# Kernel optimization log

Hardware: AMD Instinct MI355X
Metric: run time of the kernel (lower is better)

The kernel has to match this reference:

```python
"""One hybrid decoder layer with parallel head groups (Hymba-style integration).

The normalised residual stream feeds ONE combined input projection whose columns are
partitioned between two head groups:
  * group A (8 heads x 64): native sparse attention (compressed-block, gathered top-k
    selected-block and sliding-window branches, own K/V per branch, sigmoid gates),
  * group B (512 channels = 8 channel groups x 64): short gated convolution
    y = B * conv_w3(C * h),
and each group has its own SiLU gate path (Mamba-style widening). The gated group
outputs are concatenated and mapped back by ONE output projection, then added to x.

Inputs : x (BATCH, SEQ, D_MODEL) float32; every weight carries a leading DEPTH axis.
Output : (BATCH, SEQ, D_MODEL).
"""
import jax, jax.numpy as jnp
from jax import lax
import numpy as np

D_MODEL = 1024
BATCH = 8
SEQ = 4096
DEPTH = 1

D_MIX = D_MODEL
HEAD_DIM = 64
NSA_HEADS = 8
NSA_KV_HEADS = 2
NSA_GROUP = NSA_HEADS // NSA_KV_HEADS
D_NSA = NSA_HEADS * HEAD_DIM
D_KV = NSA_KV_HEADS * HEAD_DIM
D_CONV = D_MIX - D_NSA
CONV_WIDTH = 3
N_BRANCH = 3
ROPE_THETA = 500000.0
ROT_DIM = HEAD_DIM // 4
CMP_LEN = 32
CMP_STRIDE = 16
CMP_HIDDEN = 2 * HEAD_DIM
SEL_BLOCK = 64
SEL_TOPK = 16
WINDOW = 512
Q_BLOCK = 64
EPS = 1e-6
NEG_INF = -1e30
FORCE_SCORE = 1e9
SPLIT_SIZES = (D_NSA, 6 * D_KV, N_BRANCH * NSA_HEADS, D_NSA, D_CONV, D_CONV, D_CONV, D_CONV)
D_IN = sum(SPLIT_SIZES)
SPLIT_POINTS = tuple(int(v) for v in np.cumsum(SPLIT_SIZES)[:-1])


def rms_norm(x, w):
    xf = x.astype(jnp.float32)
    xf = xf * lax.rsqrt(jnp.mean(xf * xf, axis=-1, keepdims=True) + EPS)
    return (xf * w.astype(jnp.float32)).astype(x.dtype)


def apply_rope(x, pos):
    inv_freq = ROPE_THETA ** (-jnp.arange(0, ROT_DIM, 2, dtype=jnp.float32) / ROT_DIM)
    ang = pos.astype(jnp.float32)[:, None] * inv_freq[None, :]
    cos = jnp.cos(ang)[:, None, :]
    sin = jnp.sin(ang)[:, None, :]
    xr = x[..., :ROT_DIM].astype(jnp.float32)
    x1, x2 = xr[..., :ROT_DIM // 2], xr[..., ROT_DIM // 2:]
    rot = jnp.concatenate([x1 * cos - x2 * sin, x2 * cos + x1 * sin], axis=-1)
    return jnp.concatenate([rot.astype(x.dtype), x[..., ROT_DIM:]], axis=-1)


def masked_softmax(s, mask):
    p = jax.nn.softmax(jnp.where(mask, s, NEG_INF), axis=-1)
    return jnp.where(mask, p, 0.0)


def compress_blocks(kv, pos_emb, w1, b1, w2):
    B_, S_, G_, dh = kv.shape
    halves = kv.reshape(B_, S_ // CMP_STRIDE, CMP_STRIDE, G_, dh)
    blocks = jnp.concatenate([halves[:, :-1], halves[:, 1:]], axis=2)
    blocks = blocks + pos_emb[None, None, :, None, :]
    nc = blocks.shape[1]
    flat = jnp.moveaxis(blocks, 3, 2).reshape(B_, nc, G_, CMP_LEN * dh)
    hid = jax.nn.silu(jnp.einsum('bcgf,fh->bcgh', flat, w1) + b1)
    return jnp.einsum('bcgh,hd->bcgd', hid, w2)


def cmp_sel_overlap(nc, ns):
    cs = jnp.arange(nc) * CMP_STRIDE
    ce = cs + CMP_LEN
    ss = jnp.arange(ns) * SEL_BLOCK
    se = ss + SEL_BLOCK
    ov = jnp.clip(jnp.minimum(ce[:, None], se[None, :]) - jnp.maximum(cs[:, None], ss[None, :]), 0)
    return ov.astype(jnp.float32) / CMP_LEN


def hybrid_layer(x, norm_w, w_in, q_norm_w, k_norm_w, cmp_k_pos, cmp_k_w1, cmp_k_b1, cmp_k_w2,
                 cmp_v_pos, cmp_v_w1, cmp_v_b1, cmp_v_w2, conv_w, conv_b, w_out):
    B_, S_, _ = x.shape
    G, R, dh = NSA_KV_HEADS, NSA_GROUP, HEAD_DIM
    nc = S_ // CMP_STRIDE - 1
    ns = S_ // SEL_BLOCK
    n_sel = min(SEL_TOPK, ns)
    nqb = S_ // Q_BLOCK

    h = rms_norm(x, norm_w)
    proj = jnp.einsum('bsd,de->bse', h, w_in)
    q, kv_all, gate_logits, nsa_z, cv_h, cv_b, cv_c, cv_z = jnp.split(proj, SPLIT_POINTS, axis=-1)

    pos = jnp.arange(S_)
    q = apply_rope(rms_norm(q.reshape(B_, S_, NSA_HEADS, dh), q_norm_w), pos)
    k_c, v_c, k_s, v_s, k_w, v_w = [t.reshape(B_, S_, G, dh) for t in jnp.split(kv_all, 6, axis=-1)]
    cmp_end = jnp.arange(nc) * CMP_STRIDE + (CMP_LEN - 1)
    k_c = apply_rope(rms_norm(compress_blocks(k_c, cmp_k_pos, cmp_k_w1, cmp_k_b1, cmp_k_w2),
                              k_norm_w[0]), cmp_end)
    v_c = compress_blocks(v_c, cmp_v_pos, cmp_v_w1, cmp_v_b1, cmp_v_w2)
    k_s = apply_rope(rms_norm(k_s, k_norm_w[1]), pos)
    k_w = apply_rope(rms_norm(k_w, k_norm_w[2]), pos)
    k_sel_blk = k_s.reshape(B_, ns, SEL_BLOCK, G, dh).transpose(0, 3, 1, 2, 4)
    v_sel_blk = v_s.reshape(B_, ns, SEL_BLOCK, G, dh).transpose(0, 3, 1, 2, 4)
    pad = ((0, 0), (WINDOW, 0), (0, 0), (0, 0))
    k_w_pad = jnp.pad(k_w, pad)
    v_w_pad = jnp.pad(v_w, pad)
    overlap = cmp_sel_overlap(nc, ns)
    scale = HEAD_DIM ** -0.5
    b_ix = jnp.arange(B_)[:, None, None, None]
    g_ix = jnp.arange(G)[None, :, None, None]
    blk = jnp.arange(ns)
    tok_in_blk = jnp.arange(SEL_BLOCK)
    win_off = jnp.arange(Q_BLOCK + WINDOW)

    def query_block(args):
        qb, i = args
        t = i * Q_BLOCK + jnp.arange(Q_BLOCK)
        s_c = jnp.einsum('bgqrd,bcgd->bgqrc', qb, k_c).astype(jnp.float32) * scale
        p_c = masked_softmax(s_c, (cmp_end[None, :] <= t[:, None])[None, None, :, None, :])
        o_cmp = jnp.einsum('bgqrc,bcgd->bgqrd', p_c.astype(v_c.dtype), v_c)
        imp = jnp.einsum('bgqrc,cn->bgqn', p_c, overlap)
        cur = t[:, None] // SEL_BLOCK
        forced = (blk[None, :] == 0) | (blk[None, :] == cur) | (blk[None, :] == cur - 1)
        visible = blk[None, :] * SEL_BLOCK <= t[:, None]
        imp = jnp.where(forced, FORCE_SCORE, jnp.where(visible, imp, -1.0))
        _, idx = lax.top_k(imp, n_sel)
        k_g = k_sel_blk[b_ix, g_ix, idx]
        v_g = v_sel_blk[b_ix, g_ix, idx]
        s_s = jnp.einsum('bgqrd,bgqnld->bgqrnl', qb, k_g).astype(jnp.float32) * scale
        tok = idx[..., None] * SEL_BLOCK + tok_in_blk
        mask_s = tok <= t[None, None, :, None, None]
        n_tok = n_sel * SEL_BLOCK
        p_s = masked_softmax(s_s.reshape(B_, G, Q_BLOCK, R, n_tok),
                             mask_s.reshape(B_, G, Q_BLOCK, 1, n_tok))
        o_slc = jnp.einsum('bgqrm,bgqmd->bgqrd', p_s.astype(v_g.dtype),
                           v_g.reshape(B_, G, Q_BLOCK, n_tok, dh))
        start = i * Q_BLOCK
        k_wb = lax.dynamic_slice_in_dim(k_w_pad, start, Q_BLOCK + WINDOW, axis=1)
        v_wb = lax.dynamic_slice_in_dim(v_w_pad, start, Q_BLOCK + WINDOW, axis=1)
        key_pos = start - WINDOW + win_off
        mask_w = ((key_pos[None, :] <= t[:, None]) & (key_pos[None, :] > t[:, None] - WINDOW)
                  & (key_pos[None, :] >= 0))
        s_w = jnp.einsum('bgqrd,bkgd->bgqrk', qb, k_wb).astype(jnp.float32) * scale
        p_w = masked_softmax(s_w, mask_w[None, None, :, None, :])
        o_win = jnp.einsum('bgqrk,bkgd->bgqrd', p_w.astype(v_wb.dtype), v_wb)
        return o_cmp, o_slc, o_win

    q_blocks = q.reshape(B_, nqb, Q_BLOCK, G, R, dh).transpose(1, 0, 3, 2, 4, 5)
    o_cmp, o_slc, o_win = lax.map(query_block, (q_blocks, jnp.arange(nqb)))

    def unblock(o):
        return o.transpose(1, 0, 3, 2, 4, 5).reshape(B_, S_, NSA_HEADS, dh)

    gates = jax.nn.sigmoid(gate_logits.astype(jnp.float32)).astype(x.dtype)
    gates = gates.reshape(B_, S_, NSA_HEADS, N_BRANCH)
    o_nsa = (gates[..., 0:1] * unblock(o_cmp) + gates[..., 1:2] * unblock(o_slc)
             + gates[..., 2:3] * unblock(o_win))
    o_nsa = o_nsa.reshape(B_, S_, D_NSA) * jax.nn.silu(nsa_z)

    u = cv_c * cv_h
    conv = lax.conv_general_dilated(u, conv_w[:, None, :], window_strides=(1,),
                                    padding=[(CONV_WIDTH - 1, 0)],
                                    dimension_numbers=('NWC', 'WIO', 'NWC'),
                                    feature_group_count=D_CONV) + conv_b
    o_conv = cv_b * conv * jax.nn.silu(cv_z)

    mix = jnp.concatenate([o_nsa, o_conv], axis=-1)
    return x + jnp.einsum('bse,ed->bsd', mix, w_out)


def setup_inputs(seed: int = 0) -> dict:
    key = jax.random.key(seed)
    ks = jax.random.split(key, 17)
    L = DEPTH

    def nrm(k, shape, scale):
        return jax.random.normal(k, shape, jnp.float32) * scale

    f_in = CMP_LEN * HEAD_DIM
    return {
        "x": nrm(ks[0], (BATCH, SEQ, D_MODEL), 1.0),
        "norm_w": 1.0 + nrm(ks[1], (L, D_MODEL), 0.01),
        "w_in": nrm(ks[2], (L, D_MODEL, D_IN), D_MODEL ** -0.5),
        "q_norm_w": 1.0 + nrm(ks[3], (L, HEAD_DIM), 0.01),
        "k_norm_w": 1.0 + nrm(ks[4], (L, N_BRANCH, HEAD_DIM), 0.01),
        "cmp_k_pos": nrm(ks[5], (L, CMP_LEN, HEAD_DIM), 0.02),
        "cmp_k_w1": nrm(ks[6], (L, f_in, CMP_HIDDEN), f_in ** -0.5),
        "cmp_k_b1": nrm(ks[7], (L, CMP_HIDDEN), 0.01),
        "cmp_k_w2": nrm(ks[8], (L, CMP_HIDDEN, HEAD_DIM), CMP_HIDDEN ** -0.5),
        "cmp_v_pos": nrm(ks[9], (L, CMP_LEN, HEAD_DIM), 0.02),
        "cmp_v_w1": nrm(ks[10], (L, f_in, CMP_HIDDEN), f_in ** -0.5),
        "cmp_v_b1": nrm(ks[11], (L, CMP_HIDDEN), 0.01),
        "cmp_v_w2": nrm(ks[12], (L, CMP_HIDDEN, HEAD_DIM), CMP_HIDDEN ** -0.5),
        "conv_w": nrm(ks[13], (L, CONV_WIDTH, D_CONV), CONV_WIDTH ** -0.5),
        "conv_b": nrm(ks[14], (L, D_CONV), 0.01),
        "w_out": nrm(ks[15], (L, D_MIX, D_MODEL), D_MIX ** -0.5),
    }


def reference(x, norm_w, w_in, q_norm_w, k_norm_w, cmp_k_pos, cmp_k_w1, cmp_k_b1, cmp_k_w2,
              cmp_v_pos, cmp_v_w1, cmp_v_b1, cmp_v_w2, conv_w, conv_b, w_out):
    for l in range(DEPTH):
        x = hybrid_layer(x, norm_w[l], w_in[l], q_norm_w[l], k_norm_w[l], cmp_k_pos[l],
                         cmp_k_w1[l], cmp_k_b1[l], cmp_k_w2[l], cmp_v_pos[l], cmp_v_w1[l],
                         cmp_v_b1[l], cmp_v_w2[l], conv_w[l], conv_b[l], w_out[l])
    return x
```

## Files before the change

kernel.hip:

```cpp
#include <hip/hip_runtime.h>
#include <hip/hip_cooperative_groups.h>
#include <cstdio>
#include <cstdint>
namespace cg = cooperative_groups;

#ifndef FUSED
#define FUSED 1
#endif
#define REP0 1
#define REP1 1
#define REP2 1
#define REP3 1
#define REP4 1

#define DI __device__ __forceinline__
typedef unsigned short u16;
using bf16x8 = __attribute__((ext_vector_type(8))) short;
using s16x4 = __attribute__((ext_vector_type(4))) short;
using f32x4 = __attribute__((ext_vector_type(4))) float;
using f32x16 = __attribute__((ext_vector_type(16))) float;
using u32x4 = __attribute__((ext_vector_type(4))) unsigned;
using u32x2 = __attribute__((ext_vector_type(2))) unsigned;
typedef __bf16 bf2_t __attribute__((ext_vector_type(2)));
typedef float fl2_t __attribute__((ext_vector_type(2)));
// ... 99 lines not shown
    const int nn = i * 8 + (tid >> 6), kk = tid & 63;
    dst[(size_t)(nt * 64 + nn) * ldd + kt * 64 + kk] = f2bf(tile[kk * 65 + nn]);
  }
  __syncthreads();
}

__device__ void phase_prep(const Params& p, char* smem, int bid, int nb) {
  int tid_ = threadIdx.x; asm volatile("" : "+v"(tid_));
  const int tid = tid_, lane = tid & 63, wid = __builtin_amdgcn_readfirstlane(tid >> 6);
  constexpr int J_X = 1024, J_TW = 1024, J_TO = 256, J_T1 = 64, J_T2 = 2, J_CK = 16, J_ROPE = 64;
  constexpr int TOTAL = J_X + J_TW + J_TO + 2 * J_T1 + 2 * J_T2 + J_CK + J_ROPE;
  if (bid == 0 && tid < 8) ws_counter(p)[tid] = 0u;
  for (int j = bid; j < TOTAL; j += nb) {
    int jj = j;
    if (jj < J_X) {
      const int row0 = jj * 32 + wid * 4;
      float4 v[4][4]; float ss[4];
#pragma unroll
      for (int r = 0; r < 4; ++r) {
        const float4* xr = (const float4*)(p.x + (size_t)(row0 + r) * DM);
#pragma unroll
        for (int i = 0; i < 4; ++i) v[r][i] = xr[i * 64 + lane];
      }
#pragma unroll
      for (int r = 0; r < 4; ++r) {
        float a = 0.f;
#pragma unroll
        for (int i = 0; i < 4; ++i) a += v[r][i].x * v[r][i].x + v[r][i].y * v[r][i].y + v[r][i].z * v[r][i].z + v[r][i].w * v[r][i].w;
#pragma unroll
        for (int o = 32; o >= 1; o >>= 1) a += __shfl_xor(a, o);
        ss[r] = a;
      }
#pragma unroll
      for (int r = 0; r < 4; ++r) {
        if (lane == 0) ws_rs(p)[row0 + r] = rsqrtf(ss[r] * (1.0f / DM) + EPS);
#pragma unroll
        for (int i = 0; i < 4; ++i) {
          u32x2 o; o[0] = cvtpk(v[r][i].x, v[r][i].y); o[1] = cvtpk(v[r][i].z, v[r][i].w);
          const int rr_ = row0 + r;
          *(u32x2*)(ws_xb(p) + ((size_t)((rr_ >> 8) * 16 + i * 4 + (lane >> 4)) * 256 + (rr_ & 255)) * 64 + (lane & 15) * 4) = o;
        }
      }
      continue;
    }
    jj -= J_X;
    if (jj < J_TW) { transpose_tile(p.w_in, ws_winT(p), 1024, DIN, p.norm_w, jj & 15, jj >> 4, smem, LDK); continue; }
    jj -= J_TW;
    if (jj < J_TO) { transpose_tile(p.w_out, ws_woutT(p), 1024, 1024, nullptr, jj & 15, jj >> 4, smem, LDK); continue; }
    jj -= J_TO;
    if (jj < J_T1) { transpose_tile(p.ck_w1, ws_w1kT(p), 2048, 128, nullptr, jj & 31, jj >> 5, smem, 2048); continue; }
    jj -= J_T1;
    if (jj < J_T1) { transpose_tile(p.cv_w1, ws_w1vT(p), 2048, 128, nullptr, jj & 31, jj >> 5, smem, 2048); continue; }
    jj -= J_T1;
    if (jj < J_T2) { transpose_tile(p.ck_w2, ws_w2kT(p), 128, 64, nullptr, jj, 0, smem, 128); continue; }
    jj -= J_T2;
    if (jj < J_T2) { transpose_tile(p.cv_w2, ws_w2vT(p), 128, 64, nullptr, jj, 0, smem, 128); continue; }
    jj -= J_T2;
    if (jj < J_CK) {
      const int which = jj >> 3, chunk = jj & 7, hh = tid & 127, sub = tid >> 7;
      const float* pos = which ? p.cv_pos : p.ck_pos;
      const float* w1 = which ? p.cv_w1 : p.ck_w1;
      float acc = 0.f;
      const int f0 = chunk * 256 + sub * 64;
#pragma unroll 8
      for (int f = 0; f < 64; ++f) acc += pos[f0 + f] * w1[(size_t)(f0 + f) * 128 + hh];
      float* red = (float*)smem;
      red[sub * 128 + hh] = acc;
      __syncthreads();
      if (tid < 128) ws_ckpart(p)[(which * 8 + chunk) * 128 + tid] = red[tid] + red[128 + tid] + red[256 + tid] + red[384 + tid];
      __syncthreads();
      continue;
    }
    jj -= J_CK;
    {
      const int idx = jj * 512 + tid, pos = idx >> 3, fi = idx & 7;
      const float ang = (float)pos * c_invf[fi];
      float s, c; sincosf(ang, &s, &c);
      ws_rope(p)[idx * 2] = c; ws_rope(p)[idx * 2 + 1] = s;
    }
  }
}

DI int kimg_off(int row, int d) { return row * 64 + (((d >> 3) ^ ((row >> 1) & 7)) * 8) + (d & 7); }
DI int vimg_off(int d, int key) { return d * 64 + (((key >> 3) ^ ((d >> 1) & 7)) * 8) + ((((key >> 2) & 1) ^ ((d >> 4) & 1)) * 4) + (key & 3); }

constexpr int G_ASZ = 256 * 128, G_BSZ = 256 * 128, G_STAGE = G_ASZ + G_BSZ;
constexpr int G_ROPE = 2 * G_STAGE, G_RS = G_ROPE + 256 * 64;
static_assert(G_RS + 1024 <= SMEM_BYTES, "GEMM LDS layout exceeds the dynamic LDS size");
#define WAIT_VM(n) asm volatile("s_waitcnt vmcnt(" #n ")" ::: "memory")

template <int EPI>
__device__ void gemm_phase(const Params& p, char* smem, int bid, int nb) {
  constexpr int NT = EPI == 0 ? 16 : 4;
  constexpr int MT = 128;
  const u16* __restrict__ A = EPI == 0 ? ws_xb(p) : ws_mix(p);
  const u16* __restrict__ Bt = EPI == 0 ? ws_winT(p) : ws_woutT(p);
  int tid_ = threadIdx.x; asm volatile("" : "+v"(tid_));
  const int tid = tid_, lane = tid & 63, wid = __builtin_amdgcn_readfirstlane(tid >> 6), fr = lane & 15, fq = lane >> 4;
  const int wr = wid >> 2, wc = wid & 3;
  const bool xmap = (nb == 256);
  const int xcd = bid & 7, li = bid >> 3;
  const int ntiles = xmap ? (EPI == 0 ? 8 : 2) : (MT * NT - bid + nb - 1) / nb;
  auto tile_of = [&](int ti, int& m0, int& n0) {
    if (xmap) {
      const int sg = ti * 8 + xcd;
      if (EPI == 0) { m0 = ((sg >> 1) * 4 + (li >> 3)) * 256; n0 = ((sg & 1) * 8 + (li & 7)) * 256; }
      else { m0 = (sg * 8 + (li >> 2)) * 256; n0 = (li & 3) * 256; }
    } else { const int tile = bid + ti * nb; const int mt = tile / NT; m0 = mt * 256; n0 = (tile - mt * NT) * 256; }
  };
  const int nsteps = ntiles * 16;
  const unsigned lds0 = (unsigned)(uintptr_t)smem;
  const int gsw = (lane & 7) ^ ((wid & 1) * 4 + (lane >> 4));
  const int grow = wid * 8 + (lane >> 3);
  auto issue = [&](int step, int stage) {
    int m0, n0; tile_of(step >> 4, m0, n0);
    const int kt = step & 15;
    const u16* ag = EPI == 0 ? A + ((size_t)((m0 >> 8) * 16 + kt) * 256 + grow) * 64 + gsw * 8 : A + (size_t)(m0 + grow) * LDK + kt * 64 + gsw * 8;
    const size_t astep = EPI == 0 ? (size_t)64 * 64 : (size_t)64 * LDK;
    const int brow = EPI == 0 ? ((grow & ~31) | ((grow & 0x0C) << 1) | ((grow & 0x10) >> 2) | (grow & 3)) : grow;
    const u16* bg_ = Bt + (size_t)(n0 + brow) * LDK + kt * 64 + gsw * 8;
    const unsigned dst = (unsigned)__builtin_amdgcn_readfirstlane((int)(lds0 + stage * G_STAGE + wid * 1024));
#pragma unroll
    for (int i = 0; i < 4; ++i) glds16(ag + i * astep, dst + i * 8192);
#pragma unroll
    for (int i = 0; i < 4; ++i) glds16(bg_ + (size_t)i * 64 * LDK, dst + G_ASZ + i * 8192);
    if (EPI == 0 && kt == 8) {
      const int t0 = m0 & 4095;
      const unsigned sd = (unsigned)__builtin_amdgcn_readfirstlane((int)(lds0 + G_ROPE + wid * 1024));
      glds16(ws_rope(p) + (size_t)t0 * 16 + tid * 4, sd);
      glds16(ws_rope(p) + (size_t)t0 * 16 + (512 + tid) * 4, sd + 8192);
      if (wid == 0) glds16(ws_rs(p) + m0 + lane * 4, lds0 + G_RS);
    }
  };
  const int ca0 = ((fq ^ (fr >> 1)) * 16), ca1 = (((4 + fq) ^ (fr >> 1)) * 16);
  f32x4 acc[8][4];
#pragma unroll
  for (int m = 0; m < 8; ++m)
#pragma unroll
    for (int n = 0; n < 4; ++n) acc[m][n] = f32x4{0.f, 0.f, 0.f, 0.f};
  __syncthreads();
  if (nsteps > 0) issue(0, 0);
  for (int s = 0; s < nsteps; ++s) {
    WAIT_VM(0);
    __builtin_amdgcn_s_waitcnt(0x0F70);
    __builtin_amdgcn_s_barrier();
    if (s + 1 < nsteps) issue(s + 1, (s + 1) & 1);
    {
      const char* ab = smem + (s & 1) * G_STAGE + (wr * 128 + fr) * 128;
      const char* bb = smem + (s & 1) * G_STAGE + G_ASZ + (wc * 64 + fr) * 128;
#pragma unroll
      for (int ks = 0; ks < 2; ++ks) {
        bf16x8 af[8], bf[4];
        const int co = ks ? ca1 : ca0;
#pragma unroll
        for (int n = 0; n < 4; ++n) bf[n] = *(const bf16x8*)(bb + n * 16 * 128 + co);
#pragma unroll
        for (int m = 0; m < 8; ++m) af[m] = *(const bf16x8*)(ab + m * 16 * 128 + co);
#pragma unroll
        for (int m = 0; m < 8; ++m)
#pragma unroll
          for (int n = 0; n < 4; ++n) acc[m][n] = MFMA16(bf[n], af[m], acc[m][n]);
      }
    }
    if ((s & 15) != 15) continue;
    int m0, n0; tile_of(s >> 4, m0, n0);
    const int rbase = m0 + wr * 128;
    const int cb = n0 + wc * 64;
// ... 50 lines not shown
            for (int k = 0; k < 16; ++k) v[k] = v[k] * rr * w[k];
            const float4* rp = (const float4*)(smem + G_ROPE + lrow * 64);
            const float4 c01 = rp[0], c23 = rp[1], c45 = rp[2], c67 = rp[3];
            const float cc[8] = {c01.x, c01.z, c23.x, c23.z, c45.x, c45.z, c67.x, c67.z};
            const float sn[8] = {c01.y, c01.w, c23.y, c23.w, c45.y, c45.w, c67.y, c67.w};
#pragma unroll
            for (int e = 0; e < 8; ++e) {
              const float pr = __shfl_xor(v[e], 16);
              const float rot = (fq == 0) ? (v[e] * cc[e] - pr * sn[e]) : (v[e] * cc[e] + pr * sn[e]);
              v[e] = (fq < 2) ? rot : v[e];
            }
#pragma unroll
            for (int k = 0; k < 16; ++k) v[k] *= qs;
          }
          if (which == 3 || which == 5) {
            int lz = 0; asm volatile("" : "+v"(lz));
            u16* vt = (which == 3 ? ws_Vst(p) : ws_Vwt(p)) + (size_t)((b * 2 + g) * 64 + (t >> 6)) * 4096 + lz;
            const int fqx = fq + lz, key = (t & 63) + lz;
#pragma unroll
            for (int k = 0; k < 16; ++k) vt[vimg_off((k >> 3) * 32 + fqx * 8 + (k & 7), key)] = f2bf(v[k]);
          } else {
            u16* dst;
            if (seg < 8) dst = ws_Q(p) + ((size_t)((b * 2 + g) * 4096 + t) * 4 + (seg & 3)) * 64;
            else { u16* buf = which == 0 ? ws_kcraw(p) : which == 1 ? ws_vcraw(p) : which == 2 ? ws_Ks(p) : ws_Kw(p); dst = buf + ((size_t)(b * 2 + g) * 4096 + t) * 64; }
            const bool img = which >= 2;
#pragma unroll
            for (int n2 = 0; n2 < 2; ++n2) {
              u32x4 o;
#pragma unroll
              for (int e = 0; e < 4; ++e) o[e] = cvtpk(v[n2 * 8 + 2 * e], v[n2 * 8 + 2 * e + 1]);
              const int d0 = n2 * 32 + fq * 8;
              const int off = img ? (((d0 >> 3) ^ (((t & 63) >> 1) & 7)) * 8) : d0;
              *(u32x4*)(dst + off) = o;
            }
          }
          __builtin_amdgcn_sched_barrier(0);
        }
      } else {
#pragma unroll
        for (int m = 0; m < 8; ++m) {
          const size_t row = rbase + m * 16 + fr;
          const float r = *(const float*)(smem + G_RS + (wr * 128 + m * 16 + fr) * 4);
#pragma unroll
          for (int n2 = 0; n2 < 2; ++n2) {
            const int c8 = cb + n2 * 32 + fq * 8;
            if (c8 >= DIN) continue;
            float v[8];
#pragma unroll
            for (int e = 0; e < 8; ++e) v[e] = acc[m][n2 * 2 + (e >> 2)][e & 3] * r;
            if (c8 < 1304) {
              float4 o0, o1;
              o0.x = sigmoidf_(v[0]); o0.y = sigmoidf_(v[1]); o0.z = sigmoidf_(v[2]); o0.w = sigmoidf_(v[3]);
              o1.x = sigmoidf_(v[4]); o1.y = sigmoidf_(v[5]); o1.z = sigmoidf_(v[6]); o1.w = sigmoidf_(v[7]);
              float* gp = ws_gates(p) + row * 24 + (c8 - 1280);
              *(float4*)gp = o0; *(float4*)(gp + 4) = o1;
            } else if (c8 < 1816) {
              u32x4 o;
#pragma unroll
              for (int e = 0; e < 4; ++e) o[e] = cvtpk(siluf_(v[2 * e]), siluf_(v[2 * e + 1]));
              *(u32x4*)(ws_zs(p) + row * 512 + (c8 - 1304)) = o;
            } else {
              u32x4 o;
#pragma unroll
              for (int e = 0; e < 4; ++e) o[e] = cvtpk(v[2 * e], v[2 * e + 1]);
              *(u32x4*)(ws_cvb(p) + row * 2048 + (c8 - 1816)) = o;
            }
          }
          __builtin_amdgcn_sched_barrier(0);
        }
      }
    }
#pragma unroll
    for (int m = 0; m < 8; ++m)
#pragma unroll
      for (int n = 0; n < 4; ++n) acc[m][n] = f32x4{0.f, 0.f, 0.f, 0.f};
  }
}

__device__ void phase_cmp_conv(const Params& p, char* smem, int bid, int nb) {
  int tid_ = threadIdx.x; asm volatile("" : "+v"(tid_));
  const int tid = tid_, lane = tid & 63, wid = __builtin_amdgcn_readfirstlane(tid >> 6), fr = lane & 15, fq = lane >> 4;
  float* part = (float*)smem;
  char* hl = smem + 8 * 16 * 132 * 4;
  float* outl = (float*)(hl + 16 * 272);
  for (int job = bid; job < 512; job += nb) {
    const int which = job >> 8, rest = job & 255, bg = rest >> 4, ct = rest & 15;
    const u16* raw = (which ? ws_vcraw(p) : ws_kcraw(p)) + (size_t)bg * 4096 * 64;
    const u16* w1T = which ? ws_w1vT(p) : ws_w1kT(p);
    const u16* w2T = which ? ws_w2vT(p) : ws_w2kT(p);
    const float* b1 = which ? p.cv_b1 : p.ck_b1;
    f32x4 acc[8];
#pragma unroll
    for (int n = 0; n < 8; ++n) acc[n] = f32x4{0.f, 0.f, 0.f, 0.f};
    const int c = ct * 16 + fr;
#pragma unroll
    for (int k8 = 0; k8 < 8; ++k8) {
      const int ks = wid * 8 + k8;
      const int l = ks >> 1, d0 = (ks & 1) * 32 + fq * 8;
      int tt = c * 16 + l; tt = tt > 4095 ? 4095 : tt;
      const bf16x8 a = *(const bf16x8*)(raw + (size_t)tt * 64 + d0);
#pragma unroll
      for (int n = 0; n < 8; ++n) {
        const bf16x8 bb = *(const bf16x8*)(w1T + (size_t)(n * 16 + fr) * 2048 + ks * 32 + fq * 8);
        acc[n] = MFMA16(a, bb, acc[n]);
      }
    }
#pragma unroll
    for (int n = 0; n < 8; ++n)
#pragma unroll
      for (int j = 0; j < 4; ++j) part[(wid * 16 + fq * 4 + j) * 132 + n * 16 + fr] = acc[n][j];
    __syncthreads();
    {
      const int row = tid >> 5, c4 = (tid & 31) * 4;
      float4 sum = *(const float4*)(part + row * 132 + c4);
#pragma unroll
      for (int w = 1; w < 8; ++w) { const float4 v = *(const float4*)(part + (w * 16 + row) * 132 + c4); sum.x += v.x; sum.y += v.y; sum.z += v.z; sum.w += v.w; }
      float bias[4];
#pragma unroll
      for (int e = 0; e < 4; ++e) {
        float bsum = b1[c4 + e];
#pragma unroll
        for (int ch = 0; ch < 8; ++ch) bsum += ws_ckpart(p)[(which * 8 + ch) * 128 + c4 + e];
        bias[e] = bsum;
      }
      u32x2 o; o[0] = cvtpk(siluf_(sum.x + bias[0]), siluf_(sum.y + bias[1])); o[1] = cvtpk(siluf_(sum.z + bias[2]), siluf_(sum.w + bias[3]));
      *(u32x2*)(hl + row * 272 + c4 * 2) = o;
    }
    __syncthreads();
    if (wid < 4) {
      f32x4 o2 = f32x4{0.f, 0.f, 0.f, 0.f};
#pragma unroll
      for (int ks = 0; ks < 4; ++ks) {
        const bf16x8 a = *(const bf16x8*)(hl + fr * 272 + (ks * 32 + fq * 8) * 2);
        const bf16x8 bb = *(const bf16x8*)(w2T + (size_t)(wid * 16 + fr) * 128 + ks * 32 + fq * 8);
        o2 = MFMA16(a, bb, o2);
      }
#pragma unroll
      for (int j = 0; j < 4; ++j) outl[(fq * 4 + j) * 68 + wid * 16 + fr] = o2[j];
    }
    __syncthreads();
    if (tid < 256) {
      const int row = tid >> 4, d4 = (tid & 15) * 4;
      const int cc = ct * 16 + row;
      const float4 v = *(const float4*)(outl + row * 68 + d4);
      if (which == 0) {
        float ss = v.x * v.x + v.y * v.y + v.z * v.z + v.w * v.w;
        ss += __shfl_xor(ss, 1); ss += __shfl_xor(ss, 2); ss += __shfl_xor(ss, 4); ss += __shfl_xor(ss, 8);
        const float rr = rsqrtf(ss * (1.0f / 64.f) + EPS);
        float o[4] = {v.x * rr * p.k_norm_w[d4], v.y * rr * p.k_norm_w[d4 + 1], v.z * rr * p.k_norm_w[d4 + 2], v.w * rr * p.k_norm_w[d4 + 3]};
        if (d4 < 16) {
          int pos = cc * 16 + 31; pos = pos > 4095 ? 4095 : pos;
#pragma unroll
          for (int e = 0; e < 4; ++e) {
            const int d = d4 + e, dp = d ^ 8;
            const float pr = outl[row * 68 + dp] * rr * p.k_norm_w[dp];
            const float2 cs = *(const float2*)(ws_rope(p) + ((size_t)pos * 8 + (d & 7)) * 2);
            o[e] = (d < 8) ? (o[e] * cs.x - pr * cs.y) : (o[e] * cs.x + pr * cs.y);
          }
        }
        u32x2 ov; ov[0] = cvtpk(o[0], o[1]); ov[1] = cvtpk(o[2], o[3]);
        if (cc >= 255) { ov[0] = 0u; ov[1] = 0u; }
        *(u32x2*)(ws_Kc(p) + (size_t)(bg * 4 + (cc >> 6)) * 4096 + kimg_off(cc & 63, d4)) = ov;
      } else {
        const float z = (cc >= 255) ? 0.f : 1.f;
        u16* vt = ws_Vct(p) + (size_t)(bg * 4 + (cc >> 6)) * 4096;
        vt[vimg_off(d4 + 0, cc & 63)] = f2bf(v.x * z); vt[vimg_off(d4 + 1, cc & 63)] = f2bf(v.y * z);
        vt[vimg_off(d4 + 2, cc & 63)] = f2bf(v.z * z); vt[vimg_off(d4 + 3, cc & 63)] = f2bf(v.w * z);
      }
    }
    __syncthreads();
  }
  const int gw = bid * 8 + wid, nw = nb * 8;
  for (int chunk = gw; chunk < 2048; chunk += nw) {
    const int r0 = chunk * 16, t0 = r0 & 4095;
    const int ch = lane * 8;
    float cw0[8], cw1[8], cw2[8], cbv[8], u1[8], u2[8];
#pragma unroll
    for (int e = 0; e < 8; ++e) { cw0[e] = p.conv_w[ch + e]; cw1[e] = p.conv_w[512 + ch + e]; cw2[e] = p.conv_w[1024 + ch + e]; cbv[e] = p.conv_b[ch + e]; u1[e] = 0.f; u2[e] = 0.f; }
    if (t0 > 0) {
#pragma unroll
      for (int q = 0; q < 2; ++q) {
        const u16* rp = ws_cvb(p) + (size_t)(r0 - 2 + q) * 2048 + ch;
        const u32x4 hv = *(const u32x4*)(rp), cv = *(const u32x4*)(rp + 1024);
#pragma unroll
        for (int e = 0; e < 4; ++e) {
          const float ua = bflo(hv[e]) * bflo(cv[e]), ub = bfhi(hv[e]) * bfhi(cv[e]);
          if (q == 0) { u2[2 * e] = ua; u2[2 * e + 1] = ub; } else { u1[2 * e] = ua; u1[2 * e + 1] = ub; }
        }
      }
    }
#pragma unroll 4
    for (int rr = 0; rr < 16; ++rr) {
      const u16* rp = ws_cvb(p) + (size_t)(r0 + rr) * 2048 + ch;
      const u32x4 hv = *(const u32x4*)(rp), bv = *(const u32x4*)(rp + 512), cv = *(const u32x4*)(rp + 1024), zv = *(const u32x4*)(rp + 1536);
      u32x4 ov;
#pragma unroll
      for (int e = 0; e < 4; ++e) {
        const float ua = bflo(hv[e]) * bflo(cv[e]), ub = bfhi(hv[e]) * bfhi(cv[e]);
        const float ca = cw0[2 * e] * u2[2 * e] + cw1[2 * e] * u1[2 * e] + cw2[2 * e] * ua + cbv[2 * e];
        const float cbb = cw0[2 * e + 1] * u2[2 * e + 1] + cw1[2 * e + 1] * u1[2 * e + 1] + cw2[2 * e + 1] * ub + cbv[2 * e + 1];
        const float oa = bflo(bv[e]) * ca * siluf_(bflo(zv[e]));
        const float ob = bfhi(bv[e]) * cbb * siluf_(bfhi(zv[e]));
        ov[e] = cvtpk(oa, ob);
        u2[2 * e] = u1[2 * e]; u2[2 * e + 1] = u1[2 * e + 1]; u1[2 * e] = ua; u1[2 * e + 1] = ub;
      }
      *(u32x4*)(ws_mix(p) + (size_t)(r0 + rr) * LDK + 512 + ch) = ov;
    }
  }
}

constexpr int AT_NST = 5, AT_KB = 8192, AT_BUF = 16384;
constexpr int AT_F = AT_NST * AT_BUF, AT_IMPA = AT_F, AT_IMPB = AT_IMPA + 64 * 65 * 4, AT_VAL = AT_IMPA;
constexpr int AT_SELM = AT_F + 8 * 8192, AT_UNIT = AT_SELM + 512, AT_END = AT_UNIT + 16;
static_assert(AT_END <= SMEM_BYTES, "attention LDS layout exceeds the dynamic LDS size");

__device__ void phase_attn(const Params& p, char* smem, int bid, int nb, int rep) {
  int tid_ = threadIdx.x; asm volatile("" : "+v"(tid_));
  const int tid = tid_, lane = tid & 63, wid = __builtin_amdgcn_readfirstlane(tid >> 6), c32 = lane & 31, h = lane >> 5;
  const float NINF = -__builtin_inff();
  float* impa = (float*)(smem + AT_IMPA);
  float* impb = (float*)(smem + AT_IMPB);
  float* vals = (float*)(smem + AT_VAL);
  unsigned* selm = (unsigned*)(smem + AT_SELM);
  volatile int* s_unit = (volatile int*)(smem + AT_UNIT);
  const unsigned lds0 = (unsigned)(uintptr_t)smem;
  while (true) {
    if (tid == 0) *s_unit = (int)atomicAdd(ws_counter(p) + rep, 1u);
    __syncthreads();
    const int u = __builtin_amdgcn_readfirstlane(*s_unit);
    __syncthreads();
    if (u >= 1024) break;
    const int i = 63 - (u >> 4), bg = u & 15, b = bg >> 1, g = bg & 1;
    const int tl = wid * 8 + (c32 >> 2), hd = c32 & 3;
    const int t = i * 64 + tl;
    const u16* qrow = ws_Q(p) + ((size_t)(bg * 4096 + i * 64) * 4 + wid * 32 + c32) * 64;
    bf16x8 qf[4];
#pragma unroll
    for (int ks = 0; ks < 4; ++ks) qf[ks] = *(const bf16x8*)(qrow + ks * 16 + h * 8);
    const float* gp = ws_gates(p) + (size_t)(b * 4096 + t) * 24 + (g * 4 + hd) * 3;
    const float g0 = gp[0], g1 = gp[1], g2 = gp[2];
    asm volatile("" :: "v"(qf[0]), "v"(qf[1]), "v"(qf[2]), "v"(qf[3]), "v"(g0), "v"(g1), "v"(g2));
    const int ntc = (4 * i + 2) / 64 + 1, nsl = i + 1, nwin = (i < 8 ? i : 8) + 1;
    const int NT = 2 * ntc + nsl + nwin;
    const bool need_sel = i >= 16;

    f32x16 O0, O1;
#pragma unroll
    for (int r = 0; r < 16; ++r) { O0[r] = 0.f; O1[r] = 0.f; }
    float* fl = (float*)(smem + AT_F + wid * 8192) + lane;
    float m_run = NINF, l_run = 0.f, inv_l = 0.f;
    bool kill_o = false;
    unsigned sel_lo = 0xffffffffu, sel_hi = 0xffffffffu;
#define TILE_PTRS(n, kp, vp) do { \
      if ((n) < 2 * ntc) { const int tt_ = (n) < ntc ? (n) : (n) - ntc; kp = ws_Kc(p) + (size_t)(bg * 4 + tt_) * 4096; vp = ws_Vct(p) + (size_t)(bg * 4 + tt_) * 4096; } \
      else if ((n) < 2 * ntc + nsl) { const int j_ = (n) - 2 * ntc; kp = ws_Ks(p) + ((size_t)bg * 4096 + j_ * 64) * 64; vp = ws_Vst(p) + (size_t)(bg * 64 + j_) * 4096; } \
      else { const int j_ = i - nwin + 1 + ((n) - 2 * ntc - nsl); kp = ws_Kw(p) + ((size_t)bg * 4096 + j_ * 64) * 64; vp = ws_Vwt(p) + (size_t)(bg * 64 + j_) * 4096; } } while (0)
#define TISSUE(n, st_) do { const u16 *kp_, *vp_; TILE_PTRS(n, kp_, vp_); \
      const unsigned d_ = (unsigned)__builtin_amdgcn_readfirstlane((int)(lds0 + (st_) * AT_BUF + wid * 1024)); \
      glds16(kp_ + tid * 8, d_); glds16(vp_ + tid * 8, d_ + AT_KB); } while (0)
    {
      const int npre = NT < AT_NST - 1 ? NT : AT_NST - 1;
      for (int n = 0; n < npre; ++n) TISSUE(n, n);
    }
    int st_cur = 0, st_iss = AT_NST - 1;
    const int ksw = (c32 >> 1) & 7, vhs = (c32 >> 4) & 1;
    for (int n = 0; n < NT; ++n) {
      {
        const int rem = NT - 1 - n;
        if (rem >= 3) WAIT_VM(6); else if (rem == 2) WAIT_VM(4); else if (rem == 1) WAIT_VM(2); else WAIT_VM(0);
        __builtin_amdgcn_s_barrier();
        if (n + AT_NST - 1 < NT) TISSUE(n + AT_NST - 1, st_iss);
      }
      int mode, base, lo, hi;
      bool full = false, lane_on = true;
      if (n < 2 * ntc) { mode = n < ntc ? 0 : 1; base = (n < ntc ? n : n - ntc) * 64; lo = -1; hi = (t - 31) >> 4; }
      else if (n < 2 * ntc + nsl) { const int j = n - 2 * ntc; mode = 2; base = j * 64; const unsigned bit = j < 32 ? (sel_lo >> j) & 1u : (sel_hi >> (j - 32)) & 1u; lo = -1; hi = bit ? t : -1; full = j < i; lane_on = bit != 0u; }
      else { const int j = i - nwin + 1 + (n - 2 * ntc - nsl); mode = 3; base = j * 64; lo = t - 512; hi = t; full = (j < i) && (j > i - 8); }
      const int lo_rel = lo - (base + 4 * h), hi_rel = hi - (base + 4 * h);
      const char* kb = smem + st_cur * AT_BUF;
      const char* vb = kb + AT_KB;
      st_cur = st_cur == AT_NST - 1 ? 0 : st_cur + 1; st_iss = st_iss == AT_NST - 1 ? 0 : st_iss + 1;
      f32x16 S0, S1;
#pragma unroll
      for (int r = 0; r < 16; ++r) { S0[r] = 0.f; S1[r] = 0.f; }
#pragma unroll
      for (int ks = 0; ks < 4; ++ks) {
        const bf16x8 k0 = *(const bf16x8*)(kb + c32 * 128 + (((ks * 2 + h) ^ ksw) * 16));
        const bf16x8 k1 = *(const bf16x8*)(kb + (32 + c32) * 128 + (((ks * 2 + h) ^ ksw) * 16));
        S0 = MFMA32(k0, qf[ks], S0);
        S1 = MFMA32(k1, qf[ks], S1);
      }
      __builtin_amdgcn_sched_group_barrier(0x100, 8, 0);
      __builtin_amdgcn_sched_group_barrier(0x008, 8, 0);
#define ATT_BODY(MASKED) do { \
      if (MASKED) { \
        _Pragma("unroll") for (int r = 0; r < 16; ++r) { \
          const int off = (r & 3) + 8 * (r >> 2); \
          S0[r] = (off > lo_rel && off <= hi_rel) ? S0[r] : NINF; \
          S1[r] = (off + 32 > lo_rel && off + 32 <= hi_rel) ? S1[r] : NINF; \
        } \
      } \
      float alpha = 1.0f; \
      if (mode != 1) { \
        float mx = fmaxf(fmaxf(S0[0], S0[1]), S1[0]); \
        mx = fmaxf(fmaxf(mx, S1[1]), S0[2]); \
        _Pragma("unroll") for (int r = 2; r < 16; r += 2) { \
          if (r > 2) mx = fmaxf(fmaxf(mx, S0[r]), S1[r - 1]); \
          mx = fmaxf(fmaxf(mx, S0[r + 1]), S1[r]); \
        } \
        mx = fmaxf(mx, S1[15]); \
        if (!(MASKED) && !lane_on) mx = NINF; \
        mx = fmaxf(mx, __shfl_xor(mx, 32)); \
        const bool mv = (mx - m_run) > 8.0f;     \
        alpha = mv ? __builtin_amdgcn_exp2f(m_run - mx) : 1.0f; \
        m_run = mv ? mx : m_run; \
        l_run *= alpha; \
      } \
      if (kill_o) alpha = 0.f;                   \
      kill_o = false; \
      _Pragma("unroll") for (int r = 0; r < 16; ++r) { O0[r] *= alpha; O1[r] *= alpha; } \
      { \
        const float m_use = (m_run == NINF) ? 0.f : m_run; \
        const float msub = (!(MASKED) && !lane_on) ? __builtin_inff() : m_use; \
        float ps0 = 0.f, ps1 = 0.f; \
        _Pragma("unroll") for (int r = 0; r < 16; ++r) { S0[r] = __builtin_amdgcn_exp2f(S0[r] - msub); S1[r] = __builtin_amdgcn_exp2f(S1[r] - msub); ps0 += S0[r]; ps1 += S1[r]; } \
        if (mode != 1) l_run += ps0 + ps1; \
      } \
      _Pragma("unroll") for (int kk = 0; kk < 4; ++kk) {         \
        const int kr = kk >> 1, sp = kk & 1; \
        u32x4 pw; \
        _Pragma("unroll") for (int e = 0; e < 4; ++e) { \
          const float a0 = kr ? S1[8 * sp + 2 * e] : S0[8 * sp + 2 * e]; \
          const float a1 = kr ? S1[8 * sp + 2 * e + 1] : S0[8 * sp + 2 * e + 1]; \
          pw[e] = cvtpk(a0, a1); \
        } \
        const bf16x8 pf = __builtin_bit_cast(bf16x8, pw); \
        _Pragma("unroll") for (int dr = 0; dr < 2; ++dr) { \
          const char* va = vb + (32 * dr + c32) * 128 + ((h ^ vhs) * 8); \
          const s16x4 vlo = *(const s16x4*)(va + (((4 * kr + 2 * sp) ^ ksw) * 16)), vhi = *(const s16x4*)(va + (((4 * kr + 2 * sp + 1) ^ ksw) * 16)); \
          const bf16x8 vf = __builtin_shufflevector(vlo, vhi, 0, 1, 2, 3, 4, 5, 6, 7); \
          if (dr == 0) O0 = MFMA32(vf, pf, O0); else O1 = MFMA32(vf, pf, O1); \
        } \
      } \
      if ((MASKED) && mode == 1 && need_sel) {               \
        const int tt = base >> 6; \
        _Pragma("unroll") for (int kr = 0; kr < 2; ++kr) \
          _Pragma("unroll") for (int rg = 0; rg < 4; ++rg) { \
            float pv[4]; \
            _Pragma("unroll") for (int e = 0; e < 4; ++e) { \
              float v = (kr ? S1[rg * 4 + e] : S0[rg * 4 + e]) * inv_l; \
              v += __shfl_xor(v, 1); v += __shfl_xor(v, 2); \
              pv[e] = v; \
            } \
            if (hd == 0) { \
              const int nblk = tt * 16 + 8 * kr + 2 * rg + h; \
              impa[tl * 65 + nblk] = pv[0] + pv[1] + pv[2] + 0.5f * pv[3]; \
              impb[tl * 65 + nblk] = 0.5f * pv[3]; \
            } \
          } \
      } } while (0)
      if (full) ATT_BODY(false); else ATT_BODY(true);
#undef ATT_BODY
      if (n == ntc - 1) {
        const float lt = l_run + __shfl_xor(l_run, 32);
        inv_l = lt > 0.f ? 1.0f / lt : 0.f;
        kill_o = true;
      } else if (n == 2 * ntc - 1) {
        if (need_sel) {
          __syncthreads();
          const int tk = tid >> 3, nb0 = (tid & 7) * 8;
          float myv[8];
#pragma unroll
          for (int e = 0; e < 8; ++e) {
            const int nn = nb0 + e;
            const bool forced = (nn == 0) || (nn == i) || (nn == i - 1);
            float v = -1.0f;
            if (nn <= i) v = impa[tk * 65 + nn] + (nn > 0 ? impb[tk * 65 + nn - 1] : 0.f);
            if (forced) v = 1e9f;
            myv[e] = v;
            vals[tk * 65 + nn] = v;
          }
          __syncthreads();
          int cnt[8];
#pragma unroll
          for (int e = 0; e < 8; ++e) cnt[e] = 0;
          for (int mm = 0; mm < 64; ++mm) {
            const float vm = vals[tk * 65 + mm];
#pragma unroll
            for (int e = 0; e < 8; ++e) cnt[e] += (vm > myv[e] || (vm == myv[e] && mm < nb0 + e)) ? 1 : 0;
          }
          unsigned bits = 0;
#pragma unroll
          for (int e = 0; e < 8; ++e) bits |= (cnt[e] < 16 ? 1u : 0u) << e;
          unsigned wlo = (tid & 7) < 4 ? bits << (8 * (tid & 7)) : 0u;
          unsigned whi = (tid & 7) >= 4 ? bits << (8 * ((tid & 7) - 4)) : 0u;
          wlo |= __shfl_xor(wlo, 1); wlo |= __shfl_xor(wlo, 2); wlo |= __shfl_xor(wlo, 4);
          whi |= __shfl_xor(whi, 1); whi |= __shfl_xor(whi, 2); whi |= __shfl_xor(whi, 4);
          if ((tid & 7) == 0) { selm[tk * 2] = wlo; selm[tk * 2 + 1] = whi; }
          __syncthreads();
          sel_lo = selm[tl * 2]; sel_hi = selm[tl * 2 + 1];
        }
        {
          const float wgt = g0 * inv_l;
#pragma unroll
          for (int r = 0; r < 16; ++r) { fl[r * 64] = wgt * O0[r]; fl[(16 + r) * 64] = wgt * O1[r]; }
          m_run = NINF; l_run = 0.f; kill_o = true;
        }
      } else if (n == 2 * ntc + nsl - 1) {
        const float lt = l_run + __shfl_xor(l_run, 32);
        const float wgt = g1 * (lt > 0.f ? 1.0f / lt : 0.f);
#pragma unroll
        for (int r = 0; r < 16; ++r) { fl[r * 64] += wgt * O0[r]; fl[(16 + r) * 64] += wgt * O1[r]; }
        m_run = NINF; l_run = 0.f; kill_o = true;
      }
    }
#undef TILE_PTRS
#undef TISSUE
    {
      const float lt = l_run + __shfl_xor(l_run, 32);
      const float wgt = g2 * (lt > 0.f ? 1.0f / lt : 0.f);
      const size_t rowo = (size_t)(b * 4096 + t);
      const u16* zp = ws_zs(p) + rowo * 512 + (g * 4 + hd) * 64;
      u16* mp = ws_mix(p) + rowo * LDK + (g * 4 + hd) * 64;
// ... 87 lines not shown
```

Measured before the change: 1.114 ms.

## Rework V-image swizzle for 16-byte loads and co-schedule K/V compression jobs

```diff
diff --git a/kernel.hip b/kernel.hip
--- a/kernel.hip
+++ b/kernel.hip
@@ -205,7 +205,10 @@
 }
 
 DI int kimg_off(int row, int d) { return row * 64 + (((d >> 3) ^ ((row >> 1) & 7)) * 8) + (d & 7); }
-DI int vimg_off(int d, int key) { return d * 64 + (((key >> 3) ^ ((d >> 1) & 7)) * 8) + ((((key >> 2) & 1) ^ ((d >> 4) & 1)) * 4) + (key & 3); }
+DI int vimg_off(int d, int key) {
+  const int kp = (key & ~12) | ((key & 4) << 1) | ((key & 8) >> 1);
+  return d * 64 + (((kp >> 3) ^ ((d >> 1) & 7)) * 8) + (kp & 7);
+}
 
 constexpr int G_ASZ = 256 * 128, G_BSZ = 256 * 128, G_STAGE = G_ASZ + G_BSZ;
 constexpr int G_ROPE = 2 * G_STAGE, G_RS = G_ROPE + 256 * 64;
@@ -422,9 +425,9 @@
   const int tid = tid_, lane = tid & 63, wid = __builtin_amdgcn_readfirstlane(tid >> 6), fr = lane & 15, fq = lane >> 4;
   float* part = (float*)smem;
   char* hl = smem + 8 * 16 * 132 * 4;
-  float* outl = (float*)(hl + 16 * 272);
-  for (int job = bid; job < 512; job += nb) {
-    const int which = job >> 8, rest = job & 255, bg = rest >> 4, ct = rest & 15;
+  float* outl = (float*)(hl + 2 * 4352);
+  for (int job = bid; job < 256; job += nb) {
+    const int which = wid >> 2, w4 = wid & 3, bg = job >> 4, ct = job & 15;
     const u16* raw = (which ? ws_vcraw(p) : ws_kcraw(p)) + (size_t)bg * 4096 * 64;
     const u16* w1T = which ? ws_w1vT(p) : ws_w1kT(p);
     const u16* w2T = which ? ws_w2vT(p) : ws_w2kT(p);
@@ -433,9 +436,33 @@
 #pragma unroll
     for (int n = 0; n < 8; ++n) acc[n] = f32x4{0.f, 0.f, 0.f, 0.f};
     const int c = ct * 16 + fr;
-#pragma unroll
-    for (int k8 = 0; k8 < 8; ++k8) {
-      const int ks = wid * 8 + k8;
+    const int ht = tid & 255, rrow = ht >> 4, c8 = (ht & 15) * 8;
+    float bias[8];
+#pragma unroll
+    for (int e = 0; e < 8; ++e) {
+      float bsum = b1[c8 + e];
+#pragma unroll
+      for (int ch = 0; ch < 8; ++ch) bsum += ws_ckpart(p)[(which * 8 + ch) * 128 + c8 + e];
+      bias[e] = bsum;
+    }
+    bf16x8 w2f[4];
+#pragma unroll
+    for (int ks = 0; ks < 4; ++ks) w2f[ks] = *(const bf16x8*)(w2T + (size_t)(w4 * 16 + fr) * 128 + ks * 32 + fq * 8);
+    const int orow = ht >> 4, d4 = (ht & 15) * 4;
+    const int cc = ct * 16 + orow;
+    float nwv[4], nwp[4]; float2 csv[4];
+    {
+      int pos = cc * 16 + 31; pos = pos > 4095 ? 4095 : pos;
+#pragma unroll
+      for (int e = 0; e < 4; ++e) {
+        const int d = d4 + e;
+        nwv[e] = p.k_norm_w[d]; nwp[e] = p.k_norm_w[d ^ 8];
+        csv[e] = *(const float2*)(ws_rope(p) + ((size_t)pos * 8 + (d & 7)) * 2);
+      }
+    }
+#pragma unroll 4
+    for (int k16 = 0; k16 < 16; ++k16) {
+      const int ks = w4 * 16 + k16;
       const int l = ks >> 1, d0 = (ks & 1) * 32 + fq * 8;
       int tt = c * 16 + l; tt = tt > 4095 ? 4095 : tt;
       const bf16x8 a = *(const bf16x8*)(raw + (size_t)tt * 64 + d0);
@@ -451,51 +478,45 @@
       for (int j = 0; j < 4; ++j) part[(wid * 16 + fq * 4 + j) * 132 + n * 16 + fr] = acc[n][j];
     __syncthreads();
     {
-      const int row = tid >> 5, c4 = (tid & 31) * 4;
-      float4 sum = *(const float4*)(part + row * 132 + c4);
-#pragma unroll
-      for (int w = 1; w < 8; ++w) { const float4 v = *(const float4*)(part + (w * 16 + row) * 132 + c4); sum.x += v.x; sum.y += v.y; sum.z += v.z; sum.w += v.w; }
-      float bias[4];
-#pragma unroll
-      for (int e = 0; e < 4; ++e) {
-        float bsum = b1[c4 + e];
-#pragma unroll
-        for (int ch = 0; ch < 8; ++ch) bsum += ws_ckpart(p)[(which * 8 + ch) * 128 + c4 + e];
-        bias[e] = bsum;
-      }
-      u32x2 o; o[0] = cvtpk(siluf_(sum.x + bias[0]), siluf_(sum.y + bias[1])); o[1] = cvtpk(siluf_(sum.z + bias[2]), siluf_(sum.w + bias[3]));
-      *(u32x2*)(hl + row * 272 + c4 * 2) = o;
+      float sum[8];
+#pragma unroll
+      for (int e = 0; e < 8; ++e) sum[e] = bias[e];
+#pragma unroll
+      for (int w = 0; w < 4; ++w) {
+        const float4 v0 = *(const float4*)(part + ((which * 4 + w) * 16 + rrow) * 132 + c8), v1 = *(const float4*)(part + ((which * 4 + w) * 16 + rrow) * 132 + c8 + 4);
+        sum[0] += v0.x; sum[1] += v0.y; sum[2] += v0.z; sum[3] += v0.w; sum[4] += v1.x; sum[5] += v1.y; sum[6] += v1.z; sum[7] += v1.w;
+      }
+      u32x4 o;
+#pragma unroll
+      for (int e = 0; e < 4; ++e) o[e] = cvtpk(siluf_(sum[2 * e]), siluf_(sum[2 * e + 1]));
+      *(u32x4*)(hl + which * 4352 + rrow * 272 + c8 * 2) = o;
     }
     __syncthreads();
-    if (wid < 4) {
+    {
       f32x4 o2 = f32x4{0.f, 0.f, 0.f, 0.f};
 #pragma unroll
       for (int ks = 0; ks < 4; ++ks) {
-        const bf16x8 a = *(const bf16x8*)(hl + fr * 272 + (ks * 32 + fq * 8) * 2);
-        const bf16x8 bb = *(const bf16x8*)(w2T + (size_t)(wid * 16 + fr) * 128 + ks * 32 + fq * 8);
-        o2 = MFMA16(a, bb, o2);
-      }
-#pragma unroll
-      for (int j = 0; j < 4; ++j) outl[(fq * 4 + j) * 68 + wid * 16 + fr] = o2[j];
+        const bf16x8 a = *(const bf16x8*)(hl + which * 4352 + fr * 272 + (ks * 32 + fq * 8) * 2);
+        o2 = MFMA16(a, w2f[ks], o2);
+      }
+#pragma unroll
+      for (int j = 0; j < 4; ++j) outl[which * 1088 + (fq * 4 + j) * 68 + w4 * 16 + fr] = o2[j];
     }
     __syncthreads();
-    if (tid < 256) {
-      const int row = tid >> 4, d4 = (tid & 15) * 4;
-      const int cc = ct * 16 + row;
-      const float4 v = *(const float4*)(outl + row * 68 + d4);
+    {
+      const float* ol = outl + which * 1088;
+      const float4 v = *(const float4*)(ol + orow * 68 + d4);
       if (which == 0) {
         float ss = v.x * v.x + v.y * v.y + v.z * v.z + v.w * v.w;
         ss += __shfl_xor(ss, 1); ss += __shfl_xor(ss, 2); ss += __shfl_xor(ss, 4); ss += __shfl_xor(ss, 8);
         const float rr = rsqrtf(ss * (1.0f / 64.f) + EPS);
-        float o[4] = {v.x * rr * p.k_norm_w[d4], v.y * rr * p.k_norm_w[d4 + 1], v.z * rr * p.k_norm_w[d4 + 2], v.w * rr * p.k_norm_w[d4 + 3]};
+        float o[4] = {v.x * rr * nwv[0], v.y * rr * nwv[1], v.z * rr * nwv[2], v.w * rr * nwv[3]};
         if (d4 < 16) {
-          int pos = cc * 16 + 31; pos = pos > 4095 ? 4095 : pos;
 #pragma unroll
           for (int e = 0; e < 4; ++e) {
             const int d = d4 + e, dp = d ^ 8;
-            const float pr = outl[row * 68 + dp] * rr * p.k_norm_w[dp];
-            const float2 cs = *(const float2*)(ws_rope(p) + ((size_t)pos * 8 + (d & 7)) * 2);
-            o[e] = (d < 8) ? (o[e] * cs.x - pr * cs.y) : (o[e] * cs.x + pr * cs.y);
+            const float pr = ol[orow * 68 + dp] * rr * nwp[e];
+            o[e] = (d < 8) ? (o[e] * csv[e].x - pr * csv[e].y) : (o[e] * csv[e].x + pr * csv[e].y);
           }
         }
         u32x2 ov; ov[0] = cvtpk(o[0], o[1]); ov[1] = cvtpk(o[2], o[3]);
@@ -603,7 +624,7 @@
       for (int n = 0; n < npre; ++n) TISSUE(n, n);
     }
     int st_cur = 0, st_iss = AT_NST - 1;
-    const int ksw = (c32 >> 1) & 7, vhs = (c32 >> 4) & 1;
+    const int ksw = (c32 >> 1) & 7;
     for (int n = 0; n < NT; ++n) {
       {
         const int rem = NT - 1 - n;
@@ -632,6 +653,12 @@
       }
       __builtin_amdgcn_sched_group_barrier(0x100, 8, 0);
       __builtin_amdgcn_sched_group_barrier(0x008, 8, 0);
+      bf16x8 vfa[4];
+#pragma unroll
+      for (int kk = 0; kk < 2; ++kk)
+#pragma unroll
+        for (int dr = 0; dr < 2; ++dr) vfa[kk * 2 + dr] = *(const bf16x8*)(vb + (32 * dr + c32) * 128 + (((2 * kk + h) ^ ksw) * 16));
+      __builtin_amdgcn_sched_group_barrier(0x100, 4, 0);
 #define ATT_BODY(MASKED) do { \
       if (MASKED) { \
         _Pragma("unroll") for (int r = 0; r < 16; ++r) { \
@@ -676,9 +703,7 @@
         } \
         const bf16x8 pf = __builtin_bit_cast(bf16x8, pw); \
         _Pragma("unroll") for (int dr = 0; dr < 2; ++dr) { \
-          const char* va = vb + (32 * dr + c32) * 128 + ((h ^ vhs) * 8); \
-          const s16x4 vlo = *(const s16x4*)(va + (((4 * kr + 2 * sp) ^ ksw) * 16)), vhi = *(const s16x4*)(va + (((4 * kr + 2 * sp + 1) ^ ksw) * 16)); \
-          const bf16x8 vf = __builtin_shufflevector(vlo, vhi, 0, 1, 2, 3, 4, 5, 6, 7); \
+          const bf16x8 vf = kk < 2 ? vfa[(kk & 1) * 2 + dr] : *(const bf16x8*)(vb + (32 * dr + c32) * 128 + (((2 * kk + h) ^ ksw) * 16)); \
           if (dr == 0) O0 = MFMA32(vf, pf, O0); else O1 = MFMA32(vf, pf, O1); \
         } \
       } \
```

After: 1.092 ms. 2.0% less time.
